# Optimization experiments

Measured on AMD Instinct MI355X. Metric: run time of the kernel, lower is better.

The kernel has to match this reference:

```python
"""Bidirectional hybrid encoder trunk: 4 interleaved pre-norm residual layers.

Layer i uses token mixer (i mod 2):
  even layers -> windowed grouped-query attention (|t-s| <= 128), learned per-head
                 sink logit, ALiBi distance penalty, computed in banded 128-blocks
  odd layers  -> multi-head latent attention (DeepSeek-V3 style: low-rank q and kv
                 latents, decoupled shared rotary key), dense bidirectional,
                 swept in 128-query blocks
Every layer is followed by a dense SwiGLU FFN; one final RMSNorm.

Inputs:  x (BATCH, SEQ, D_MODEL) float32, positions (BATCH, SEQ) int32, weights.
Output:  (BATCH, SEQ, D_MODEL).
"""
import math
import jax, jax.numpy as jnp
from jax import lax
import numpy as np

D_MODEL = 1024
BATCH = 8
SEQ = 2048
DEPTH = 4

N_MIXERS = 2
N_A = (DEPTH + 1) // 2
N_B = DEPTH // 2

A_HEADS = 16
A_KV_HEADS = 4
A_GROUP = A_HEADS // A_KV_HEADS
A_HEAD_DIM = 64
A_QKV = A_HEADS * A_HEAD_DIM + 2 * A_KV_HEADS * A_HEAD_DIM
WINDOW = 128
BLK = 128

B_HEADS = 16
Q_LORA = 384
KV_LORA = 256
NOPE_DIM = 64
ROPE_DIM = 32
V_DIM = 64
B_IN = Q_LORA + KV_LORA + ROPE_DIM
ROPE_THETA = 10000.0

D_FF = int(math.ceil(8 * D_MODEL / 3 / 256) * 256)

EPS = 1e-6
NEG = -1e30


def _rmsnorm(x, g):
    x32 = x.astype(jnp.float32)
    y = x32 * lax.rsqrt(jnp.mean(x32 * x32, axis=-1, keepdims=True) + EPS)
    return (y * g.astype(jnp.float32)).astype(x.dtype)


def _alibi_slopes(n):
    return jnp.asarray(2.0 ** (-8.0 * np.arange(1, n + 1) / n), dtype=jnp.float32)


def _band(t, nb):
    pad = [(0, 0), (BLK, BLK)] + [(0, 0)] * (t.ndim - 2)
    tp = jnp.pad(t, pad).reshape((t.shape[0], nb + 2, BLK) + t.shape[2:])
    return jnp.concatenate([tp[:, :-2], tp[:, 1:-1], tp[:, 2:]], axis=2)


def _windowed_gqa(h, pos, w_qkv, sink, w_o):
    B, S, _ = h.shape
    nb = S // BLK
    qkv = h @ w_qkv
    q, k, v = jnp.split(qkv, [A_HEADS * A_HEAD_DIM, A_HEADS * A_HEAD_DIM + A_KV_HEADS * A_HEAD_DIM], axis=-1)
    q = q.reshape(B, nb, BLK, A_KV_HEADS, A_GROUP, A_HEAD_DIM) * (A_HEAD_DIM ** -0.5)
    kb = _band(k.reshape(B, S, A_KV_HEADS, A_HEAD_DIM), nb)
    vb = _band(v.reshape(B, S, A_KV_HEADS, A_HEAD_DIM), nb)
    qi = jnp.arange(nb)[:, None] * BLK + jnp.arange(BLK)[None, :]
    ki = (jnp.arange(nb)[:, None] - 1) * BLK + jnp.arange(3 * BLK)[None, :]
    mask = (jnp.abs(qi[:, :, None] - ki[:, None, :]) <= WINDOW) & (ki >= 0)[:, None, :] & (ki < S)[:, None, :]
    qpos = pos.reshape(B, nb, BLK)
    kpos = _band(pos, nb)
    dist = jnp.abs(qpos[:, :, :, None] - kpos[:, :, None, :]).astype(jnp.float32)
    slopes = _alibi_slopes(A_HEADS).reshape(A_KV_HEADS, A_GROUP)
    scores = jnp.einsum('bnqkgd,bnskd->bnkgqs', q, kb).astype(jnp.float32)
    scores = scores - slopes[None, None, :, :, None, None] * dist[:, :, None, None]
    scores = jnp.where(mask[None, :, None, None], scores, NEG)
    sink_col = jnp.broadcast_to(sink.astype(jnp.float32).reshape(1, 1, A_KV_HEADS, A_GROUP, 1, 1),
                                scores.shape[:-1] + (1,))
    p = jax.nn.softmax(jnp.concatenate([scores, sink_col], axis=-1), axis=-1)[..., :-1]
    out = jnp.einsum('bnkgqs,bnskd->bnqkgd', p.astype(vb.dtype), vb)
    return out.reshape(B, S, A_HEADS * A_HEAD_DIM) @ w_o


def _rope(t, pos):
    half = ROPE_DIM // 2
    inv_freq = ROPE_THETA ** (-jnp.arange(half, dtype=jnp.float32) * 2.0 / ROPE_DIM)
    ang = pos.astype(jnp.float32)[:, :, None] * inv_freq[None, None, :]
    cos = jnp.cos(ang)[:, :, None, :]
    sin = jnp.sin(ang)[:, :, None, :]
    t32 = t.astype(jnp.float32)
    t1, t2 = t32[..., :half], t32[..., half:]
    return jnp.concatenate([t1 * cos - t2 * sin, t1 * sin + t2 * cos], axis=-1).astype(t.dtype)


def _mla(h, pos, w_in, g_q, g_kv, w_uq, w_ukv, w_o):
    B, S, _ = h.shape
    nb = S // BLK
    lat = h @ w_in
    cq, ckv, k_rope = jnp.split(lat, [Q_LORA, Q_LORA + KV_LORA], axis=-1)
    cq = _rmsnorm(cq, g_q)
    ckv = _rmsnorm(ckv, g_kv)
    q = (cq @ w_uq).reshape(B, S, B_HEADS, NOPE_DIM + ROPE_DIM)
    kv = (ckv @ w_ukv).reshape(B, S, B_HEADS, NOPE_DIM + V_DIM)
    q_nope, q_rope = q[..., :NOPE_DIM], q[..., NOPE_DIM:]
    k_nope, v = kv[..., :NOPE_DIM], kv[..., NOPE_DIM:]
    q_rope = _rope(q_rope, pos)
    k_rope = _rope(k_rope[:, :, None, :], pos)
    k = jnp.concatenate([k_nope, jnp.broadcast_to(k_rope, (B, S, B_HEADS, ROPE_DIM))], axis=-1)
    q = jnp.concatenate([q_nope, q_rope], axis=-1) * ((NOPE_DIM + ROPE_DIM) ** -0.5)
    qb = q.reshape(B, nb, BLK, B_HEADS, NOPE_DIM + ROPE_DIM).transpose(1, 0, 2, 3, 4)

    def attend(qblk):
        s = jnp.einsum('bqhd,bkhd->bhqk', qblk, k).astype(jnp.float32)
        p = jax.nn.softmax(s, axis=-1)
        return jnp.einsum('bhqk,bkhd->bqhd', p.astype(v.dtype), v)

    o = lax.map(attend, qb)
    o = o.transpose(1, 0, 2, 3, 4).reshape(B, S, B_HEADS * V_DIM)
    return o @ w_o


def _swiglu(h, w_gu, w_down):
    g, u = jnp.split(h @ w_gu, 2, axis=-1)
    return (jax.nn.silu(g) * u) @ w_down


def setup_inputs(seed: int = 0) -> dict:
    key = jax.random.key(seed)
    ks = jax.random.split(key, 20)

    def w(k, shape, fan_in):
        return jax.random.normal(k, shape, jnp.float32) * (fan_in ** -0.5)

    def gain(k, shape):
        return 1.0 + 0.02 * jax.random.normal(k, shape, jnp.float32)

    x = jax.random.normal(ks[0], (BATCH, SEQ, D_MODEL), jnp.float32)
    offset = jax.random.randint(ks[1], (BATCH, 1), 0, 1024, dtype=jnp.int32)
    positions = offset + jnp.arange(SEQ, dtype=jnp.int32)[None, :]
    return {
        "x": x,
        "positions": positions,
        "norm_mix": gain(ks[2], (DEPTH, D_MODEL)),
        "norm_ffn": gain(ks[3], (DEPTH, D_MODEL)),
        "a_w_qkv": w(ks[4], (N_A, D_MODEL, A_QKV), D_MODEL),
        "a_sink": 0.5 * jax.random.normal(ks[5], (N_A, A_HEADS), jnp.float32),
        "a_w_o": w(ks[6], (N_A, A_HEADS * A_HEAD_DIM, D_MODEL), A_HEADS * A_HEAD_DIM),
        "b_w_in": w(ks[7], (N_B, D_MODEL, B_IN), D_MODEL),
        "b_g_q": gain(ks[8], (N_B, Q_LORA)),
        "b_g_kv": gain(ks[9], (N_B, KV_LORA)),
        "b_w_uq": w(ks[10], (N_B, Q_LORA, B_HEADS * (NOPE_DIM + ROPE_DIM)), Q_LORA),
        "b_w_ukv": w(ks[11], (N_B, KV_LORA, B_HEADS * (NOPE_DIM + V_DIM)), KV_LORA),
        "b_w_o": w(ks[12], (N_B, B_HEADS * V_DIM, D_MODEL), B_HEADS * V_DIM),
        "ffn_w_gu": w(ks[13], (DEPTH, D_MODEL, 2 * D_FF), D_MODEL),
        "ffn_w_down": w(ks[14], (DEPTH, D_FF, D_MODEL), D_FF),
        "final_norm": gain(ks[15], (D_MODEL,)),
    }


def reference(x, positions, norm_mix, norm_ffn, a_w_qkv, a_sink, a_w_o, b_w_in, b_g_q, b_g_kv,
              b_w_uq, b_w_ukv, b_w_o, ffn_w_gu, ffn_w_down, final_norm):
    h = x
    for i in range(DEPTH):
        j = i // N_MIXERS
        hn = _rmsnorm(h, norm_mix[i])
        if i % N_MIXERS == 0:
            mix = _windowed_gqa(hn, positions, a_w_qkv[j], a_sink[j], a_w_o[j])
        else:
            mix = _mla(hn, positions, b_w_in[j], b_g_q[j], b_g_kv[j], b_w_uq[j], b_w_ukv[j], b_w_o[j])
        h = h + mix.astype(h.dtype)
        h = h + _swiglu(_rmsnorm(h, norm_ffn[i]), ffn_w_gu[i], ffn_w_down[i]).astype(h.dtype)
    return _rmsnorm(h, final_norm)
```

## Files before the change

### kernel.hip

```cpp
#include <hip/hip_runtime.h>
#include <hip/hip_cooperative_groups.h>
#include <cstdio>
#include <cstdint>
namespace cg = cooperative_groups;

#define LAS __attribute__((address_space(3)))
typedef unsigned short bf16_t;
typedef short bf16x8 __attribute__((ext_vector_type(8)));
typedef short s16x4 __attribute__((ext_vector_type(4)));
typedef float f32x4 __attribute__((ext_vector_type(4)));
typedef float f32x16 __attribute__((ext_vector_type(16)));
typedef unsigned u32x4 __attribute__((ext_vector_type(4)));
typedef unsigned u32x2 __attribute__((ext_vector_type(2)));
typedef int i32x4 __attribute__((ext_vector_type(4)));

constexpr int NB = 8, SEQ = 2048, DM = 1024, T = NB * SEQ;
constexpr int AQKV = 1536, BIN = 672, BINP = 768, QL = 384, KVL = 256, UQ = 1536, UKV = 2048, DFF = 2816, GU = 2 * DFF;
constexpr float EPSN = 1e-6f;
constexpr float LOG2E = 1.4426950408889634f;

constexpr size_t MiB = 1u << 20;
constexpr size_t SZ_WQKV = (size_t)AQKV * DM * 2, SZ_WO = (size_t)DM * DM * 2, SZ_WIN = (size_t)BINP * DM * 2, SZ_WUQ = (size_t)UQ * QL * 2,
                 SZ_WUKV = (size_t)UKV * KVL * 2, SZ_WGU = (size_t)GU * DM * 2, SZ_WDN = (size_t)DM * DFF * 2;
constexpr size_t WS_WQKV = 1 * MiB;
// ... 101 lines not shown
            for (int m = 0; m < 4; ++m)
#pragma unroll
                for (int n = 0; n < 2; ++n) acc[a][b][m][n] = (f32x4){0.f, 0.f, 0.f, 0.f};
    }
    bf16x8 At[4][2], B0[2][2], B1[2][2];
    const char* cA = (const char*)g.A + (size_t)cur.pm * tstepA; const char* cB = (const char*)g.Bt + (size_t)cur.pn * tstepB;
    PG8_STAGE(PG8_SB(0, 0), cB, voffB); PG8_STAGE(PG8_SB(0, 1), cB + hstepB, voffB); PG8_STAGE(PG8_SA(0, 0), cA, voffA); PG8_STAGE(PG8_SA(0, 1), cA + hstepA, voffA);
    if (wr == 1) PG8_BAR;
    PG8_WAIT_V(2); PG8_BAR;
    PG8_STAGE(PG8_SB(1, 0), cB + kstep, voffB); PG8_STAGE(PG8_SA(1, 0), cA + kstep, voffA); PG8_STAGE(PG8_SB(1, 1), cB + hstepB + kstep, voffB);
    PG8_WAIT_V(6); PG8_BAR;
    for (;;) {
        const bool has_next = S.next(ui + 1, nxt);
        const char* nA = has_next ? (const char*)g.A + (size_t)nxt.pm * tstepA : cA; const char* nB = has_next ? (const char*)g.Bt + (size_t)nxt.pn * tstepB : cB;
#pragma unroll 1
        for (int t = 0; t < nt; t += 2) {
            const bool last = (t == nt - 2);
            const char* a1 = cA + (size_t)(t + 1) * kstep;
            const char* a2 = last ? nA : cA + (size_t)(t + 2) * kstep; const char* b2 = last ? nB : cB + (size_t)(t + 2) * kstep;
            const char* a3 = a2 + kstep; const char* b3 = b2 + kstep;
            PG8_LDB(B0, 0, 0); PG8_LDB(B1, 0, 1); PG8_SCHED; PG8_LDA(At, 0, 0); PG8_STAGE(PG8_SA(1, 1), a1 + hstepA, voffA);
            PG8_WAIT_V(8); PG8_WAIT_L(0); PG8_BAR; PG8_MMA(0, 0, At, B0); PG8_MMA(0, 1, At, B1); PG8_BAR; PG8_SCHED;
            PG8_LDA(At, 0, 1); PG8_STAGE(PG8_SB(0, 0), b2, voffB); PG8_STAGE(PG8_SB(0, 1), b2 + hstepB, voffB); PG8_STAGE(PG8_SA(0, 0), a2, voffA);
            PG8_WAIT_V(8); PG8_WAIT_L(0); PG8_BAR; PG8_MMA(1, 0, At, B0); PG8_MMA(1, 1, At, B1); PG8_BAR; PG8_SCHED;
            PG8_LDB(B0, 1, 0); PG8_LDB(B1, 1, 1); PG8_SCHED; PG8_LDA(At, 1, 0); PG8_STAGE(PG8_SA(0, 1), a2 + hstepA, voffA);
            PG8_WAIT_V(8); PG8_WAIT_L(0); PG8_BAR; PG8_MMA(0, 0, At, B0); PG8_MMA(0, 1, At, B1); PG8_BAR; PG8_SCHED;
            PG8_LDA(At, 1, 1); PG8_STAGE(PG8_SB(1, 0), b3, voffB); PG8_STAGE(PG8_SB(1, 1), b3 + hstepB, voffB); PG8_STAGE(PG8_SA(1, 0), a3, voffA);
            PG8_WAIT_V(8); PG8_WAIT_L(0); PG8_BAR; PG8_MMA(1, 0, At, B0); PG8_MMA(1, 1, At, B1); PG8_BAR; PG8_SCHED;
        }
        if constexpr (ALIGN_EPI) { if (wr == 0) PG8_BAR; }
        { const int l2 = tid_from_wave(wave_s) & 63; E(acc, cur, wr, wc, l2 & 15, l2 >> 4); }
        if (!has_next) break;
        if constexpr (Epi::ACC_INIT) { const int l3 = tid_from_wave(wave_s) & 63; E.init(acc, nxt, wr, wc, l3 & 15, l3 >> 4); }
        else {
#pragma unroll
        for (int a = 0; a < 2; ++a)
#pragma unroll
            for (int b = 0; b < 2; ++b)
#pragma unroll
                for (int m = 0; m < 4; ++m)
#pragma unroll
                    for (int n = 0; n < 2; ++n) acc[a][b][m][n] = (f32x4){0.f, 0.f, 0.f, 0.f};
        }
        cur = nxt; cA = nA; cB = nB; ++ui;
        if constexpr (ALIGN_EPI) { if (wr == 1) PG8_BAR; }
    }
    PG8_WAIT_V(0);
    if constexpr (!ALIGN_EPI) { if (wr == 0) PG8_BAR; }
    PG8_BAR;
#undef PG8_SA
#undef PG8_SB
#undef PG8_STAGE
#undef PG8_LDA
#undef PG8_LDB
#undef PG8_MMA
#undef PG8_WAIT_V
#undef PG8_WAIT_L
#undef PG8_BAR
#undef PG8_SCHED
}
}

typedef f32x4 AccT[2][2][4][2];
struct RowScale { const float* ssq; int stride, off, n4; float inv_dim; };
__device__ __forceinline__ void load_rstd(float (&rs)[2][4], const RowScale& R, int row0, int fq) {
#pragma unroll
    for (int ai = 0; ai < 2; ++ai)
#pragma unroll
        for (int m = 0; m < 4; ++m) {
            const int row = row0 + ai * 128 + m * 16;
            f32x4 v = (f32x4){0.f, 0.f, 0.f, 0.f};
            if (fq < R.n4) v = *(const f32x4*)(R.ssq + (size_t)row * R.stride + R.off + 4 * fq);
            float s = (v[0] + v[1]) + (v[2] + v[3]);
            s += xor_lane<16>(s); s = xhalf_sum(s);
            rs[ai][m] = rsqrtf(s * R.inv_dim + EPSN);
        }
}
__device__ __forceinline__ float dot4(f32x4 v) { return (v[0] * v[0] + v[1] * v[1]) + (v[2] * v[2] + v[3] * v[3]); }

struct EpiBf16S {
    static constexpr bool PERM = true, ACC_INIT = false;
    bf16_t* O; int ldc; RowScale R; int scale_tiles; float scale0;
    __device__ __forceinline__ void operator()(const AccT& acc, const pg8::Unit& u, int wr, int wc, int fr, int fq) const {
        const int row0 = u.pm * 256 + wr * 64 + fr;
        float rs[2][4]; load_rstd(rs, R, row0, fq);
        const float sc = (u.pn < scale_tiles) ? scale0 : 1.f;
        const int col0 = u.pn * 256 + wc * 32 + 8 * fq;
#pragma unroll
        for (int ai = 0; ai < 2; ++ai)
#pragma unroll
            for (int m = 0; m < 4; ++m) { bf16_t* rowp = O + (size_t)(row0 + ai * 128 + m * 16) * ldc + col0; const float f = rs[ai][m] * sc;
#pragma unroll
                for (int bj = 0; bj < 2; ++bj) { const f32x4 v0 = acc[ai][bj][m][0] * f, v1 = acc[ai][bj][m][1] * f;
                    u32x4 w; w.x = cvt_pk_bf16(v0[0], v0[1]); w.y = cvt_pk_bf16(v0[2], v0[3]); w.z = cvt_pk_bf16(v1[0], v1[1]); w.w = cvt_pk_bf16(v1[2], v1[3]);
                    *(u32x4*)(rowp + bj * 128) = w; } }
    }
};

struct EpiQkvA {
    static constexpr bool PERM = true, ACC_INIT = false;
    bf16_t* Q; bf16_t* Kc; bf16_t* Vc; RowScale R; float scale0;
    __device__ __forceinline__ void operator()(const AccT& acc, const pg8::Unit& u, int wr, int wc, int fr, int fq) const {
        const int row0 = u.pm * 256 + wr * 64 + fr;
        float rs[2][4]; load_rstd(rs, R, row0, fq);
        const float sc = (u.pn < 4) ? scale0 : 1.f;
#pragma unroll
        for (int ai = 0; ai < 2; ++ai)
#pragma unroll
            for (int m = 0; m < 4; ++m) { const int row = row0 + ai * 128 + m * 16; const int b = row >> 11, key = row & 2047; const float f = rs[ai][m] * sc;
#pragma unroll
                for (int bj = 0; bj < 2; ++bj) { const f32x4 v0 = acc[ai][bj][m][0] * f, v1 = acc[ai][bj][m][1] * f;
                    u32x4 w; w.x = cvt_pk_bf16(v0[0], v0[1]); w.y = cvt_pk_bf16(v0[2], v0[3]); w.z = cvt_pk_bf16(v1[0], v1[1]); w.w = cvt_pk_bf16(v1[2], v1[3]);
                    const int cc = bj * 128 + wc * 32 + 8 * fq, kvh = cc >> 6, e6 = cc & 63;
                    bf16_t* dst;
                    if (u.pn < 4) dst = Q + (size_t)row * AQKV + u.pn * 256 + cc;
                    else if (u.pn == 4) dst = Kc + ((size_t)((b * 4 + kvh) * 8 + (e6 >> 3)) * SEQ + key) * 8;
                    else dst = Vc + ((size_t)((b * 4 + kvh) * 2 + (e6 >> 5)) * SEQ + key) * 32 + (e6 & 31);
                    *(u32x4*)dst = w; } }
    }
};
struct EpiKvB {
    static constexpr bool PERM = true, ACC_INIT = false;
    bf16_t* Kc; bf16_t* Vc; RowScale R;
    __device__ __forceinline__ void operator()(const AccT& acc, const pg8::Unit& u, int wr, int wc, int fr, int fq) const {
        const int row0 = u.pm * 256 + wr * 64 + fr;
        float rs[2][4]; load_rstd(rs, R, row0, fq);
        const int cc = wc * 32 + 8 * fq;
#pragma unroll
        for (int ai = 0; ai < 2; ++ai)
#pragma unroll
            for (int m = 0; m < 4; ++m) { const int row = row0 + ai * 128 + m * 16; const int b = row >> 11, key = row & 2047; const float f = rs[ai][m];
#pragma unroll
                for (int bj = 0; bj < 2; ++bj) { const f32x4 v0 = acc[ai][bj][m][0] * f, v1 = acc[ai][bj][m][1] * f;
                    u32x4 w; w.x = cvt_pk_bf16(v0[0], v0[1]); w.y = cvt_pk_bf16(v0[2], v0[3]); w.z = cvt_pk_bf16(v1[0], v1[1]); w.w = cvt_pk_bf16(v1[2], v1[3]);
                    const int h = u.pn * 2 + bj;
                    bf16_t* dst;
                    if (wc < 2) dst = Kc + ((size_t)((b * 16 + h) * 8 + (cc >> 3)) * SEQ + key) * 8;
                    else dst = Vc + ((size_t)((b * 16 + h) * 2 + ((cc - 64) >> 5)) * SEQ + key) * 32 + ((cc - 64) & 31);
                    *(u32x4*)dst = w; } }
    }
};
__device__ __forceinline__ float silu_mul(float g, float u) { return g * __builtin_amdgcn_rcpf(1.f + __expf(-g)) * u; }
struct EpiSwiglu {
    static constexpr bool PERM = true, ACC_INIT = false;
    bf16_t* O; RowScale R;
    __device__ __forceinline__ void operator()(const AccT& acc, const pg8::Unit& u, int wr, int wc, int fr, int fq) const {
        const int row0 = u.pm * 256 + wr * 64 + fr;
        float rs[2][4]; load_rstd(rs, R, row0, fq);
        const int col0 = u.pn * 128 + wc * 32 + 8 * fq;
#pragma unroll
        for (int ai = 0; ai < 2; ++ai)
#pragma unroll
            for (int m = 0; m < 4; ++m) { bf16_t* rowp = O + (size_t)(row0 + ai * 128 + m * 16) * DFF + col0; const float f = rs[ai][m];
                const f32x4 g0 = acc[ai][0][m][0] * f, g1 = acc[ai][0][m][1] * f, u0 = acc[ai][1][m][0] * f, u1 = acc[ai][1][m][1] * f;
                u32x4 w; w.x = cvt_pk_bf16(silu_mul(g0[0], u0[0]), silu_mul(g0[1], u0[1])); w.y = cvt_pk_bf16(silu_mul(g0[2], u0[2]), silu_mul(g0[3], u0[3]));
                w.z = cvt_pk_bf16(silu_mul(g1[0], u1[0]), silu_mul(g1[1], u1[1])); w.w = cvt_pk_bf16(silu_mul(g1[2], u1[2]), silu_mul(g1[3], u1[3]));
                *(u32x4*)rowp = w; }
    }
};
struct EpiResid {
    static constexpr bool PERM = true, ACC_INIT = true;
    bf16_t* hb; float* ssq;
    __device__ __forceinline__ void init(AccT& acc, const pg8::Unit& u, int wr, int wc, int fr, int fq) const {
        const int row0 = u.pm * 256 + wr * 64 + fr; const int col0 = u.pn * 256 + wc * 32 + 8 * fq;
#pragma unroll
        for (int ai = 0; ai < 2; ++ai)
#pragma unroll
            for (int m = 0; m < 4; ++m) { const bf16_t* rp = hb + (size_t)(row0 + ai * 128 + m * 16) * DM + col0;
#pragma unroll
                for (int bj = 0; bj < 2; ++bj) { const u32x4 o = *(const u32x4*)(rp + bj * 128);
                    acc[ai][bj][m][0] = (f32x4){__uint_as_float(o.x << 16), __uint_as_float(o.x & 0xffff0000u), __uint_as_float(o.y << 16), __uint_as_float(o.y & 0xffff0000u)};
                    acc[ai][bj][m][1] = (f32x4){__uint_as_float(o.z << 16), __uint_as_float(o.z & 0xffff0000u), __uint_as_float(o.w << 16), __uint_as_float(o.w & 0xffff0000u)}; } }
    }
    __device__ __forceinline__ void operator()(const AccT& acc, const pg8::Unit& u, int wr, int wc, int fr, int fq) const {
        const int row0 = u.pm * 256 + wr * 64 + fr; const int col0 = u.pn * 256 + wc * 32 + 8 * fq;
#pragma unroll
        for (int ai = 0; ai < 2; ++ai)
#pragma unroll
            for (int m = 0; m < 4; ++m) { const int row = row0 + ai * 128 + m * 16; bf16_t* rp = hb + (size_t)row * DM + col0; float ss = 0.f;
#pragma unroll
                for (int bj = 0; bj < 2; ++bj) { const f32x4 v0 = acc[ai][bj][m][0], v1 = acc[ai][bj][m][1];
                    ss += dot4(v0) + dot4(v1);
                    u32x4 w; w.x = cvt_pk_bf16(v0[0], v0[1]); w.y = cvt_pk_bf16(v0[2], v0[3]); w.z = cvt_pk_bf16(v1[0], v1[1]); w.w = cvt_pk_bf16(v1[2], v1[3]);
                    *(u32x4*)(rp + bj * 128) = w; }
                ss += xor_lane<16>(ss); ss = xhalf_sum(ss);
                if (fq == 0) ssq[(size_t)row * 16 + u.pn * 4 + wc] = ss; }
    }
};
struct EpiLat {
    static constexpr bool PERM = false, ACC_INIT = false;
    bf16_t* lat; float* ssql; bf16_t* kr; const float* cosT; const float* sinT; RowScale R;
    __device__ __forceinline__ void operator()(const AccT& acc, const pg8::Unit& u, int wr, int wc, int fr, int fq) const {
        const int row0 = u.pm * 256 + wr * 64 + fr; const int col0 = u.pn * 256 + wc * 32 + 4 * fq;
        float rs[2][4]; load_rstd(rs, R, row0, fq);
#pragma unroll
        for (int ai = 0; ai < 2; ++ai)
#pragma unroll
            for (int m = 0; m < 4; ++m) { const int row = row0 + ai * 128 + m * 16; const float f = rs[ai][m];
#pragma unroll
                for (int bj = 0; bj < 2; ++bj) { float ss = 0.f;
#pragma unroll
                    for (int n = 0; n < 2; ++n) { const f32x4 v = acc[ai][bj][m][n] * f; ss += dot4(v); u32x2 w; w.x = cvt_pk_bf16(v[0], v[1]); w.y = cvt_pk_bf16(v[2], v[3]);
                        *(u32x2*)(lat + (size_t)row * BINP + col0 + bj * 128 + n * 16) = w; }
                    ss += xor_lane<16>(ss); ss = xhalf_sum(ss);
                    if (fq == 0) ssql[(size_t)row * 24 + u.pn * 8 + bj * 4 + wc] = ss; }
                if (u.pn == 2 && wc == 0) { const f32x4 t1 = acc[ai][1][m][0] * f, t2 = acc[ai][1][m][1] * f;
                    const f32x4 c = *(const f32x4*)(cosT + (size_t)row * 16 + 4 * fq), s = *(const f32x4*)(sinT + (size_t)row * 16 + 4 * fq);
                    const f32x4 o1 = t1 * c - t2 * s, o2 = t1 * s + t2 * c; u32x2 w1, w2; w1.x = cvt_pk_bf16(o1[0], o1[1]); w1.y = cvt_pk_bf16(o1[2], o1[3]); w2.x = cvt_pk_bf16(o2[0], o2[1]); w2.y = cvt_pk_bf16(o2[2], o2[3]);
                    const int b = row >> 11, key = row & 2047; bf16_t* kd = kr + ((size_t)(b * 4 + (fq >> 1)) * SEQ + key) * 8 + 4 * (fq & 1); *(u32x2*)kd = w1; *(u32x2*)(kd + (size_t)2 * SEQ * 8) = w2; } }
    }
};
struct EpiUq {
    static constexpr bool PERM = false, ACC_INIT = false;
    bf16_t* qm; const float* cosT; const float* sinT; RowScale R; float qscale;
    __device__ __forceinline__ void operator()(const AccT& acc, const pg8::Unit& u, int wr, int wc, int fr, int fq) const {
        const int row0 = u.pm * 256 + wr * 64 + fr; const int col0 = u.pn * 256 + wc * 32 + 4 * fq;
        float rs[2][4]; load_rstd(rs, R, row0, fq);
        const int G0 = u.pn * 8 + wc; const bool rp0 = (G0 % 3) == 2, rp1 = ((G0 + 4) % 3) == 2;
#pragma unroll
        for (int ai = 0; ai < 2; ++ai)
#pragma unroll
            for (int m = 0; m < 4; ++m) { const int row = row0 + ai * 128 + m * 16; const float f = rs[ai][m] * qscale;
                f32x4 c = (f32x4){1.f, 1.f, 1.f, 1.f}, s = (f32x4){0.f, 0.f, 0.f, 0.f};
                if (rp0 || rp1) { c = *(const f32x4*)(cosT + (size_t)row * 16 + 4 * fq); s = *(const f32x4*)(sinT + (size_t)row * 16 + 4 * fq); }
#pragma unroll
                for (int bj = 0; bj < 2; ++bj) { f32x4 v0 = acc[ai][bj][m][0] * f, v1 = acc[ai][bj][m][1] * f;
                    if (bj == 0 ? rp0 : rp1) { const f32x4 a = v0 * c - v1 * s, b = v0 * s + v1 * c; v0 = a; v1 = b; }
                    u32x2 w0, w1; w0.x = cvt_pk_bf16(v0[0], v0[1]); w0.y = cvt_pk_bf16(v0[2], v0[3]); w1.x = cvt_pk_bf16(v1[0], v1[1]); w1.y = cvt_pk_bf16(v1[2], v1[3]);
                    bf16_t* p = qm + (size_t)row * UQ + col0 + bj * 128; *(u32x2*)p = w0; *(u32x2*)(p + 16) = w1; } }
    }
};

__device__ __forceinline__ s16x4 vtr(const LAS unsigned char* p) { typedef short v4i16_t __attribute__((ext_vector_type(4))); return __builtin_bit_cast(s16x4, __builtin_amdgcn_ds_read_tr16_b64_v4i16((LAS v4i16_t*)p)); }

template <int DQK, bool WIN>
__device__ __forceinline__ void attn_unit(LAS unsigned char* lds, const bf16_t* __restrict__ Qp, int ldq, const bf16_t* __restrict__ Kp, int ldk, const bf16_t* __restrict__ KRp,
                                          const bf16_t* __restrict__ Vp, int ldv, bf16_t* Op, int ldo, const int* __restrict__ posb, int q0, float slope2, float sink2, const int wave_s) {
    constexpr int KS = DQK * 2 + 16, KBYTES = 64 * KS, VOFF = 2 * KBYTES, VBYTES = 8192, NKS = DQK / 16;
    const int tid = tid_from_wave(wave_s);
    const int lane = tid & 63, r32 = lane & 31, hh = lane >> 5;
    const int wid = __builtin_amdgcn_readfirstlane(tid >> 6);
    const int qw0 = q0 + wid * 32;
    int kbeg = 0, kend = SEQ;
    if (WIN) { kbeg = q0 - 128 < 0 ? 0 : q0 - 128; kend = q0 + 384 > SEQ ? SEQ : q0 + 384; }
    const int NT = (kend - kbeg) >> 6;
    bf16x8 qf[NKS];
#pragma unroll
    for (int ks = 0; ks < NKS; ++ks) qf[ks] = *(const bf16x8*)(Qp + (size_t)(qw0 + r32) * ldq + ks * 16 + hh * 8);
    const int skey = tid >> 3, sc8 = tid & 7;
    const bf16_t* kg = Kp + (size_t)(kbeg + skey) * ldk + sc8 * 8;
    const bf16_t* vg = Vp + (size_t)(kbeg + skey) * ldv + sc8 * 8;
    const int kl = skey * KS + sc8 * 16;
    const int vl = VOFF + ((skey >> 3) * 2 + (sc8 >> 2)) * 512 + (skey & 7) * 64 + (sc8 & 3) * 16;
    const bf16_t* krg = KRp + (size_t)(kbeg + (tid >> 2)) * 32 + (tid & 3) * 8;
    const int krl = (tid >> 2) * KS + 128 + (tid & 3) * 16;
    const bool has_kr = (DQK == 96) && (tid < 256);
    u32x4 kreg, vreg, krreg = (u32x4){0u, 0u, 0u, 0u};
    kreg = *(const u32x4*)kg; vreg = *(const u32x4*)vg; if (has_kr) krreg = *(const u32x4*)krg;
    *(LAS u32x4*)(lds + kl) = kreg; *(LAS u32x4*)(lds + vl) = vreg; if (has_kr) *(LAS u32x4*)(lds + krl) = krreg;
    __syncthreads();
    float mrun = WIN ? sink2 : -1e30f, lrun = (WIN && hh == 0) ? 1.f : 0.f;
    f32x16 o0, o1;
#pragma unroll
    for (int i = 0; i < 16; ++i) { o0[i] = 0.f; o1[i] = 0.f; }
    const int qi = qw0 + r32; int qpos = 0; if (WIN) qpos = posb[qi];
    const int vlane = (4 * hh + ((lane & 15) >> 2)) * 64 + ((lane >> 4) & 1) * 32 + (lane & 3) * 8;
    for (int t = 0; t < NT; ++t) {
        const int buf = t & 1;
        if (t + 1 < NT) { kreg = *(const u32x4*)(kg + (size_t)(t + 1) * 64 * ldk); vreg = *(const u32x4*)(vg + (size_t)(t + 1) * 64 * ldv); if (has_kr) krreg = *(const u32x4*)(krg + (size_t)(t + 1) * 64 * 32); }
        const int k0 = kbeg + 64 * t;
        const bool active = !WIN || (k0 + 63 >= qw0 - 128 && k0 <= qw0 + 31 + 128);
        if (active) {
            const LAS unsigned char* Kb = lds + buf * KBYTES + r32 * KS + hh * 16;
            f32x16 s0, s1;
#pragma unroll
            for (int i = 0; i < 16; ++i) { s0[i] = 0.f; s1[i] = 0.f; }
#pragma unroll
            for (int ks = 0; ks < NKS; ++ks) {
                const bf16x8 a0 = *(const LAS bf16x8*)(Kb + ks * 32);
                const bf16x8 a1 = *(const LAS bf16x8*)(Kb + 32 * KS + ks * 32);
                s0 = __builtin_amdgcn_mfma_f32_32x32x16_bf16(a0, qf[ks], s0, 0, 0, 0);
                s1 = __builtin_amdgcn_mfma_f32_32x32x16_bf16(a1, qf[ks], s1, 0, 0, 0);
            }
            if (WIN) {
#pragma unroll
                for (int gq = 0; gq < 4; ++gq) {
                    const int kb0 = k0 + 8 * gq + 4 * hh;
                    const i32x4 kp0 = *(const i32x4*)(posb + kb0), kp1 = *(const i32x4*)(posb + kb0 + 32);
#pragma unroll
                    for (int e = 0; e < 4; ++e) { const int i = 4 * gq + e; const int d0 = kb0 + e - qi, d1 = d0 + 32;
                        const int p0 = kp0[e] - qpos, p1 = kp1[e] - qpos;
                        const float f0 = (float)(p0 < 0 ? -p0 : p0), f1 = (float)(p1 < 0 ? -p1 : p1);
                        s0[i] = (d0 >= -128 && d0 <= 128) ? (s0[i] - slope2 * f0) : -1e30f;
                        s1[i] = (d1 >= -128 && d1 <= 128) ? (s1[i] - slope2 * f1) : -1e30f; }
                }
            }
            float mx = fmaxf(s0[0], s1[0]);
#pragma unroll
            for (int i = 1; i < 16; ++i) mx = fmaxf(mx, fmaxf(s0[i], s1[i]));
            mx = xhalf_max(mx);
            const float mnew = fmaxf(mrun, mx);
            const float alpha = __builtin_amdgcn_exp2f(mrun - mnew);
            mrun = mnew;
            float ps = 0.f;
#pragma unroll
            for (int i = 0; i < 16; ++i) { s0[i] = __builtin_amdgcn_exp2f(s0[i] - mnew); s1[i] = __builtin_amdgcn_exp2f(s1[i] - mnew); ps += s0[i] + s1[i]; }
            lrun = lrun * alpha + ps;
#pragma unroll
            for (int i = 0; i < 16; ++i) { o0[i] *= alpha; o1[i] *= alpha; }
// ... 134 lines not shown
            __builtin_amdgcn_sched_barrier(0);
            float rm1;
#pragma unroll
            for (int j = 0; j < 4; ++j) o0 = __builtin_amdgcn_mfma_f32_32x32x16_bf16(AT_VF(vl0, vh0, j), pk0[j], o0, 0, 0, 0);
#pragma unroll
            for (int j = 0; j < 4; ++j) o1 = __builtin_amdgcn_mfma_f32_32x32x16_bf16(AT_VF(vl1, vh1, j), pk0[j], o1, 0, 0, 0);
            AT_ROWMAX(s1a, s1b, rm1);
#pragma unroll
            for (int g = 0; g < 8; ++g) { __builtin_amdgcn_sched_group_barrier(0x008, 1, 0); __builtin_amdgcn_sched_group_barrier(0x002, 3, 0); }
            __builtin_amdgcn_sched_barrier(0);
            AT_RESCALE(s1a, s1b, rm1, false);
#pragma unroll
            for (int j = 0; j < 4; ++j) { vl0[j] = vtr(vb + (4 + j) * 1024); vh0[j] = vtr(vb + (4 + j) * 1024 + 512); }
            __builtin_amdgcn_sched_barrier(0);
            bf16x8 pk1[4];
            AT_EXPPACK(s1a, s1b, pk1);
#pragma unroll
            for (int j = 0; j < 4; ++j) { vl1[j] = vtr(vb + 8192 + (4 + j) * 1024); vh1[j] = vtr(vb + 8192 + (4 + j) * 1024 + 512); }
            __builtin_amdgcn_sched_barrier(0);
#pragma unroll
            for (int j = 0; j < 4; ++j) o0 = __builtin_amdgcn_mfma_f32_32x32x16_bf16(AT_VF(vl0, vh0, j), pk1[j], o0, 0, 0, 0);
#pragma unroll
            for (int j = 0; j < 4; ++j) o1 = __builtin_amdgcn_mfma_f32_32x32x16_bf16(AT_VF(vl1, vh1, j), pk1[j], o1, 0, 0, 0);
#undef AT_ROWMAX
#undef AT_RESCALE
#undef AT_EXPPACK
#undef AT_VF
            } else {
            const LAS unsigned char* Kb = lds + so + hh * 2048 + r32 * 16;
            const LAS unsigned char* vb = lds + so + KB + vlane;
            bf16x8 kf[2 * NKS];
            bool have = false;
#pragma unroll
            for (int h = 0; h < 2; ++h) {
                if (WIN && !(k0 + 64 * h + 63 >= qw0 - 128 && k0 + 64 * h <= qw0 + 159 && k0 + 64 * h < kend)) { have = false; continue; }
                if (!have) {
#pragma unroll
                    for (int ks = 0; ks < NKS; ++ks) { kf[2 * ks] = *(const LAS bf16x8*)(Kb + ks * 4096 + h * 1024); kf[2 * ks + 1] = *(const LAS bf16x8*)(Kb + ks * 4096 + h * 1024 + 512); }
                }
                __builtin_amdgcn_sched_barrier(0);
                f32x16 sa, sb;
#pragma unroll
                for (int ks = 0; ks < NKS; ++ks) {
                    sa = __builtin_amdgcn_mfma_f32_32x32x16_bf16(kf[2 * ks], qf[ks], ks == 0 ? negm : sa, 0, 0, 0);
                    sb = __builtin_amdgcn_mfma_f32_32x32x16_bf16(kf[2 * ks + 1], qf[ks], ks == 0 ? negm : sb, 0, 0, 0);
                }
                __builtin_amdgcn_sched_barrier(0);
                s16x4 vl0[4], vh0[4], vl1[4], vh1[4];
#pragma unroll
                for (int j = 0; j < 4; ++j) { const int s16 = 4 * h + j; vl0[j] = vtr(vb + s16 * 1024); vh0[j] = vtr(vb + s16 * 1024 + 512); }
                __builtin_amdgcn_sched_barrier(0);
                if (WIN) {
                    const int kh0 = k0 + 64 * h;
                    const bool full = (kh0 >= qw0 - 97) && (kh0 + 63 <= qw0 + 128) && (kh0 + 63 < SEQ);
                    const LAS unsigned char* pb = lds + POSOFF + (kh0 - kbeg + 4 * hh) * 4;
#pragma unroll
                    for (int gq = 0; gq < 4; ++gq) {
                        const f32x4 kpa = *(const LAS f32x4*)(pb + (8 * gq) * 4), kpb = *(const LAS f32x4*)(pb + (32 + 8 * gq) * 4);
                        const int d0 = kh0 + 8 * gq + 4 * hh - qi + 128;
#pragma unroll
                        for (int e = 0; e < 4; ++e) { const int i = 4 * gq + e;
                            const float va = fmaf(-slope2, fabsf(kpa[e] - qposf), sa[i]), vb2 = fmaf(-slope2, fabsf(kpb[e] - qposf), sb[i]);
                            sa[i] = (full || (unsigned)(d0 + e) <= (unsigned)dmax) ? va : -1e30f;
                            sb[i] = (full || (unsigned)(d0 + 32 + e) <= (unsigned)dmax) ? vb2 : -1e30f; }
                    }
                }
                float rm = __builtin_fmaxf(sa[0], sb[0]);
#pragma unroll
                for (int i = 1; i < 16; ++i) rm = __builtin_fmaxf(__builtin_fmaxf(rm, sa[i]), sb[i]);
                rm = xhalf_max(rm);
                const bool first = !WIN && (t == 0) && (h == 0);
                if (first || __any(rm > 8.f)) {
                    const float dl = first ? rm : fmaxf(rm, 0.f);
                    mref += dl;
                    const float al = first ? 1.f : __builtin_amdgcn_exp2f(-dl);
                    lrun *= al;
#pragma unroll
                    for (int i = 0; i < 16; ++i) { negm[i] = -mref; o0[i] *= al; o1[i] *= al; sa[i] -= dl; sb[i] -= dl; }
                }
                float ps0 = 0.f, ps1 = 0.f;
#pragma unroll
                for (int i = 0; i < 16; ++i) { sa[i] = __builtin_amdgcn_exp2f(sa[i]); sb[i] = __builtin_amdgcn_exp2f(sb[i]); ps0 += sa[i]; ps1 += sb[i]; }
                lrun += ps0 + ps1;
                bf16x8 pk[4];
#pragma unroll
                for (int j = 0; j < 4; ++j) { u32x4 w; const int b = 8 * (j & 1);
                    if (j < 2) { w.x = cvt_pk_bf16(sa[b], sa[b + 1]); w.y = cvt_pk_bf16(sa[b + 2], sa[b + 3]); w.z = cvt_pk_bf16(sa[b + 4], sa[b + 5]); w.w = cvt_pk_bf16(sa[b + 6], sa[b + 7]); }
                    else { w.x = cvt_pk_bf16(sb[b], sb[b + 1]); w.y = cvt_pk_bf16(sb[b + 2], sb[b + 3]); w.z = cvt_pk_bf16(sb[b + 4], sb[b + 5]); w.w = cvt_pk_bf16(sb[b + 6], sb[b + 7]); }
                    pk[j] = __builtin_bit_cast(bf16x8, w); }
#pragma unroll
                for (int j = 0; j < 4; ++j) { const int s16 = 4 * h + j; vl1[j] = vtr(vb + 8192 + s16 * 1024); vh1[j] = vtr(vb + 8192 + s16 * 1024 + 512); }
                if (h == 0 && (!WIN || (k0 + 127 >= qw0 - 128 && k0 + 64 <= qw0 + 159 && k0 + 64 < kend))) {
#pragma unroll
                    for (int ks = 0; ks < NKS; ++ks) { kf[2 * ks] = *(const LAS bf16x8*)(Kb + ks * 4096 + 1024); kf[2 * ks + 1] = *(const LAS bf16x8*)(Kb + ks * 4096 + 1536); }
                    have = true;
                }
                __builtin_amdgcn_sched_barrier(0);
#pragma unroll
                for (int j = 0; j < 4; ++j) {
                    const bf16x8 v0 = (bf16x8){vl0[j][0], vl0[j][1], vl0[j][2], vl0[j][3], vh0[j][0], vh0[j][1], vh0[j][2], vh0[j][3]};
                    o0 = __builtin_amdgcn_mfma_f32_32x32x16_bf16(v0, pk[j], o0, 0, 0, 0);
                }
#pragma unroll
                for (int j = 0; j < 4; ++j) {
                    const bf16x8 v1 = (bf16x8){vl1[j][0], vl1[j][1], vl1[j][2], vl1[j][3], vh1[j][0], vh1[j][1], vh1[j][2], vh1[j][3]};
                    o1 = __builtin_amdgcn_mfma_f32_32x32x16_bf16(v1, pk[j], o1, 0, 0, 0);
                }
            }
                    }
        }
        so = so >= 2 * SB ? 0 : so + SB;
    }
    so_io = so;
    __builtin_amdgcn_s_setprio(0);
    AT_WAIT_L0(); AT_BAR();
    const float inv = 1.f / xhalf_sum(lrun);
    bf16_t* orow = Op + (size_t)qi * ldo + 8 * hh;
#pragma unroll
    for (int gp = 0; gp < 2; ++gp)
#pragma unroll
        for (int dh = 0; dh < 2; ++dh) {
            const int ga = 2 * gp, gb = 2 * gp + 1;
            unsigned ax, ay, bx2, by2;
            if (dh == 0) { ax = cvt_pk_bf16(o0[4 * ga] * inv, o0[4 * ga + 1] * inv); ay = cvt_pk_bf16(o0[4 * ga + 2] * inv, o0[4 * ga + 3] * inv); bx2 = cvt_pk_bf16(o0[4 * gb] * inv, o0[4 * gb + 1] * inv); by2 = cvt_pk_bf16(o0[4 * gb + 2] * inv, o0[4 * gb + 3] * inv); }
            else { ax = cvt_pk_bf16(o1[4 * ga] * inv, o1[4 * ga + 1] * inv); ay = cvt_pk_bf16(o1[4 * ga + 2] * inv, o1[4 * ga + 3] * inv); bx2 = cvt_pk_bf16(o1[4 * gb] * inv, o1[4 * gb + 1] * inv); by2 = cvt_pk_bf16(o1[4 * gb + 2] * inv, o1[4 * gb + 3] * inv); }
            const auto rx = __builtin_amdgcn_permlane32_swap(ax, bx2, false, false);
            const auto ry = __builtin_amdgcn_permlane32_swap(ay, by2, false, false);
            u32x4 w; w.x = rx[0]; w.y = ry[0]; w.z = rx[1]; w.w = ry[1];
            *(u32x4*)(orow + 32 * dh + 16 * gp) = w;
        }
#undef AT_STAGE_U
}


__device__ __forceinline__ void attn_win_cu(LAS unsigned char* lds, const bf16_t* __restrict__ Qp, int ldq, const bf16_t* __restrict__ Kc, const bf16_t* __restrict__ Vc, bf16_t* Op, int ldo,
                                            const float* __restrict__ posfb, int R0, int hbase, const float* __restrict__ sinkp, const int wave_s) {
    constexpr int VOFFW = 65536, POSW = 132096, NKS = 4;
    const int tid = tid_from_wave(wave_s);
    const int lane = tid & 63, r32 = lane & 31, hh = lane >> 5;
    const int wid = __builtin_amdgcn_readfirstlane(tid >> 6);
    const int kbase = R0 - 128;
    AT_WAIT_V(0);
#pragma unroll
    for (int g = 0; g < 8; ++g) { int k = kbase + 64 * g + lane; k = k < 0 ? 0 : (k >= SEQ ? SEQ - 1 : k);
        AT_DMA(Kc + ((size_t)wid * SEQ + k) * 8, lds + wid * 8192 + g * 1024); }
#pragma unroll
    for (int pce = 0; pce < 8; ++pce) { const int id = wid * 8 + pce, dh = id >> 5, blk = id & 31; int k = kbase + 16 * blk + (lane >> 2); k = k < 0 ? 0 : (k >= SEQ ? SEQ - 1 : k);
        AT_DMA(Vc + (size_t)dh * SEQ * 32 + (size_t)k * 32 + (lane & 3) * 8, lds + VOFFW + dh * 32768 + blk * 1024); }
    { int k = kbase + tid; k = k < 0 ? 0 : (k >= SEQ ? SEQ - 1 : k); *(LAS float*)(lds + POSW + tid * 4) = posfb[k]; }
    const int h = hbase + (wid >> 1);
    const float slope2 = exp2f(-0.5f * (float)(h + 1)) * LOG2E, sink2 = sinkp[h] * LOG2E;
    const int vlane = (4 * hh + ((lane & 15) >> 2)) * 64 + ((lane >> 4) & 1) * 32 + (lane & 3) * 8;
    AT_WAIT_V(0); AT_WAIT_L0(); AT_BAR();
    bf16x8 qf[NKS], qn[NKS];
#pragma unroll
    for (int ks = 0; ks < NKS; ++ks) qn[ks] = *(const bf16x8*)(Qp + (size_t)(R0 + 32 * (wid & 1) + r32) * ldq + (wid >> 1) * 64 + ks * 16 + hh * 8);
#pragma unroll 1
    for (int i = 0; i < 4; ++i) {
        const int qw0 = R0 + 64 * i + 32 * (wid & 1), qi = qw0 + r32;
        const int dmax = (SEQ - 1 - qi + 128) < 256 ? (SEQ - 1 - qi + 128) : 256;
#pragma unroll
        for (int ks = 0; ks < NKS; ++ks) qf[ks] = qn[ks];
        if (i < 3) {
#pragma unroll
            for (int ks = 0; ks < NKS; ++ks) qn[ks] = *(const bf16x8*)(Qp + (size_t)(qi + 64) * ldq + (wid >> 1) * 64 + ks * 16 + hh * 8);
        }
        const float qposf = *(const LAS float*)(lds + POSW + (qi - kbase) * 4);
        float mref = sink2, lrun = (hh == 0) ? 1.f : 0.f;
        f32x16 o0, o1, negm;
#pragma unroll
        for (int e = 0; e < 16; ++e) { o0[e] = 0.f; o1[e] = 0.f; negm[e] = -mref; }
        int hlo = i; if (kbase < 0 && hlo < 2) hlo = 2;
        int hhi = i + 4; { const int lim = (SEQ - 1 - kbase) >> 6; if (hhi > lim) hhi = lim; }
        bf16x8 kf[2 * NKS];
        { const LAS unsigned char* Kb0 = lds + hh * 8192 + (64 * hlo + r32) * 16;
#pragma unroll
          for (int ks = 0; ks < NKS; ++ks) { kf[2 * ks] = *(const LAS bf16x8*)(Kb0 + ks * 16384); kf[2 * ks + 1] = *(const LAS bf16x8*)(Kb0 + ks * 16384 + 512); } }
#pragma unroll 1
        for (int hf = hlo; hf <= hhi; ++hf) {
            const int kh0 = kbase + 64 * hf;
            const LAS unsigned char* Kb = lds + hh * 8192 + (64 * hf + r32) * 16;
            const LAS unsigned char* vb = lds + VOFFW + (4 * hf) * 1024 + vlane;
            s16x4 vl0[4], vh0[4], vl1[4], vh1[4];
#pragma unroll
            for (int j = 0; j < 4; ++j) { vl0[j] = vtr(vb + j * 1024); vh0[j] = vtr(vb + j * 1024 + 512); }
            __builtin_amdgcn_sched_barrier(0);
            f32x16 sa, sb;
#pragma unroll
            for (int ks = 0; ks < NKS; ++ks) {
                sa = __builtin_amdgcn_mfma_f32_32x32x16_bf16(kf[2 * ks], qf[ks], ks == 0 ? negm : sa, 0, 0, 0);
                sb = __builtin_amdgcn_mfma_f32_32x32x16_bf16(kf[2 * ks + 1], qf[ks], ks == 0 ? negm : sb, 0, 0, 0);
            }
#pragma unroll
            for (int j = 0; j < 4; ++j) { vl1[j] = vtr(vb + 32768 + j * 1024); vh1[j] = vtr(vb + 32768 + j * 1024 + 512); }
            if (hf < hhi) {
#pragma unroll
                for (int ks = 0; ks < NKS; ++ks) { kf[2 * ks] = *(const LAS bf16x8*)(Kb + 1024 + ks * 16384); kf[2 * ks + 1] = *(const LAS bf16x8*)(Kb + 1024 + ks * 16384 + 512); }
            }
            __builtin_amdgcn_sched_barrier(0);
            {
                const bool full = (kh0 >= qw0 - 97) && (kh0 + 63 <= qw0 + 128);
                const LAS unsigned char* pb = lds + POSW + (64 * hf + 4 * hh) * 4;
#pragma unroll
                for (int gq = 0; gq < 4; ++gq) {
                    const f32x4 kpa = *(const LAS f32x4*)(pb + (8 * gq) * 4), kpb = *(const LAS f32x4*)(pb + (32 + 8 * gq) * 4);
                    const int d0 = kh0 + 8 * gq + 4 * hh - qi + 128;
#pragma unroll
                    for (int e = 0; e < 4; ++e) { const int ii = 4 * gq + e;
                        const float va = fmaf(-slope2, fabsf(kpa[e] - qposf), sa[ii]), vb2 = fmaf(-slope2, fabsf(kpb[e] - qposf), sb[ii]);
                        sa[ii] = (full || (unsigned)(d0 + e) <= (unsigned)dmax) ? va : -1e30f;
                        sb[ii] = (full || (unsigned)(d0 + 32 + e) <= (unsigned)dmax) ? vb2 : -1e30f; }
                }
            }
            float rm = __builtin_fmaxf(sa[0], sb[0]);
#pragma unroll
            for (int e = 1; e < 16; ++e) rm = __builtin_fmaxf(__builtin_fmaxf(rm, sa[e]), sb[e]);
            rm = xhalf_max(rm);
            if (__any(rm > 8.f)) {
                const float dl = fmaxf(rm, 0.f); mref += dl; const float al = __builtin_amdgcn_exp2f(-dl); lrun *= al;
#pragma unroll
                for (int e = 0; e < 16; ++e) { negm[e] = -mref; o0[e] *= al; o1[e] *= al; sa[e] -= dl; sb[e] -= dl; }
                asm volatile("" : "+v"(negm));
            }
            float ps0 = 0.f, ps1 = 0.f;
#pragma unroll
            for (int e = 0; e < 16; ++e) { sa[e] = __builtin_amdgcn_exp2f(sa[e]); sb[e] = __builtin_amdgcn_exp2f(sb[e]); ps0 += sa[e]; ps1 += sb[e]; }
            lrun += ps0 + ps1;
            bf16x8 pk[4];
#pragma unroll
            for (int j = 0; j < 4; ++j) { u32x4 w; const int b = 8 * (j & 1);
                if (j < 2) { w.x = cvt_pk_bf16(sa[b], sa[b + 1]); w.y = cvt_pk_bf16(sa[b + 2], sa[b + 3]); w.z = cvt_pk_bf16(sa[b + 4], sa[b + 5]); w.w = cvt_pk_bf16(sa[b + 6], sa[b + 7]); }
                else { w.x = cvt_pk_bf16(sb[b], sb[b + 1]); w.y = cvt_pk_bf16(sb[b + 2], sb[b + 3]); w.z = cvt_pk_bf16(sb[b + 4], sb[b + 5]); w.w = cvt_pk_bf16(sb[b + 6], sb[b + 7]); }
                pk[j] = __builtin_bit_cast(bf16x8, w); }
#pragma unroll
            for (int j = 0; j < 4; ++j) {
                const bf16x8 v0 = (bf16x8){vl0[j][0], vl0[j][1], vl0[j][2], vl0[j][3], vh0[j][0], vh0[j][1], vh0[j][2], vh0[j][3]};
                o0 = __builtin_amdgcn_mfma_f32_32x32x16_bf16(v0, pk[j], o0, 0, 0, 0);
            }
#pragma unroll
            for (int j = 0; j < 4; ++j) {
                const bf16x8 v1 = (bf16x8){vl1[j][0], vl1[j][1], vl1[j][2], vl1[j][3], vh1[j][0], vh1[j][1], vh1[j][2], vh1[j][3]};
                o1 = __builtin_amdgcn_mfma_f32_32x32x16_bf16(v1, pk[j], o1, 0, 0, 0);
            }
        }
        const float inv = 1.f / xhalf_sum(lrun);
        bf16_t* orow = Op + (size_t)qi * ldo + (wid >> 1) * 64 + 8 * hh;
#pragma unroll
        for (int gp = 0; gp < 2; ++gp)
#pragma unroll
            for (int dh = 0; dh < 2; ++dh) {
                const int ga = 2 * gp, gb = 2 * gp + 1;
                unsigned ax, ay, bx2, by2;
                if (dh == 0) { ax = cvt_pk_bf16(o0[4 * ga] * inv, o0[4 * ga + 1] * inv); ay = cvt_pk_bf16(o0[4 * ga + 2] * inv, o0[4 * ga + 3] * inv); bx2 = cvt_pk_bf16(o0[4 * gb] * inv, o0[4 * gb + 1] * inv); by2 = cvt_pk_bf16(o0[4 * gb + 2] * inv, o0[4 * gb + 3] * inv); }
                else { ax = cvt_pk_bf16(o1[4 * ga] * inv, o1[4 * ga + 1] * inv); ay = cvt_pk_bf16(o1[4 * ga + 2] * inv, o1[4 * ga + 3] * inv); bx2 = cvt_pk_bf16(o1[4 * gb] * inv, o1[4 * gb + 1] * inv); by2 = cvt_pk_bf16(o1[4 * gb + 2] * inv, o1[4 * gb + 3] * inv); }
                const auto rx = __builtin_amdgcn_permlane32_swap(ax, bx2, false, false);
                const auto ry = __builtin_amdgcn_permlane32_swap(ay, by2, false, false);
                u32x4 w; w.x = rx[0]; w.y = ry[0]; w.z = rx[1]; w.w = ry[1];
                *(u32x4*)(orow + 32 * dh + 16 * gp) = w;
            }
    }
    AT_WAIT_L0(); AT_BAR();
}

__device__ __forceinline__ void tr_item64(const float* __restrict__ W, int N, int k0, int nsrc, const float* __restrict__ gs, bf16_t* WT, int ldk, int ndst, int lane) {
    const int rq = lane >> 4, kk = k0 + 16 * rq;
    f32x4 v[16];
    if (nsrc >= 0) {
#pragma unroll
        for (int i = 0; i < 16; ++i) v[i] = *(const f32x4*)(W + (size_t)(kk + i) * N + nsrc);
        if (gs) {
#pragma unroll
            for (int i4 = 0; i4 < 4; ++i4) { const f32x4 g4 = *(const f32x4*)(gs + kk + 4 * i4);
#pragma unroll
                for (int e = 0; e < 4; ++e) v[4 * i4 + e] = v[4 * i4 + e] * g4[e]; }
        }
    } else {
#pragma unroll
        for (int i = 0; i < 16; ++i) v[i] = (f32x4){0.f, 0.f, 0.f, 0.f};
    }
#pragma unroll
    for (int e = 0; e < 4; ++e) {
        u32x4 w0, w1;
        w0.x = cvt_pk_bf16(v[0][e], v[1][e]); w0.y = cvt_pk_bf16(v[2][e], v[3][e]); w0.z = cvt_pk_bf16(v[4][e], v[5][e]); w0.w = cvt_pk_bf16(v[6][e], v[7][e]);
        w1.x = cvt_pk_bf16(v[8][e], v[9][e]); w1.y = cvt_pk_bf16(v[10][e], v[11][e]); w1.z = cvt_pk_bf16(v[12][e], v[13][e]); w1.w = cvt_pk_bf16(v[14][e], v[15][e]);
        bf16_t* d = WT + (size_t)(ndst + e) * ldk + kk;
        *(u32x4*)d = w0; *(u32x4*)(d + 8) = w1;
    }
}

__device__ __constant__ double INV_FREQ[16] = {1.0, 0.5623413251903491, 0.31622776601683794, 0.1778279410038923, 0.1, 0.05623413251903491, 0.03162277660168379, 0.01778279410038923,
                                               0.01, 0.005623413251903491, 0.0031622776601683794, 0.0017782794100389228, 0.001, 0.0005623413251903491, 0.00031622776601683794, 0.00017782794100389227};
__device__ __forceinline__ void sincos_d(double x, float& sn, float& cs) {
    const double n = rint(x * 0.15915494309189535);
    double r = fma(-n, 6.283185307179586, x); r = fma(-n, 2.4492935982947064e-16, r);
    const double r2 = r * r; double s = 1.0, c = 1.0;
#pragma unroll
    for (int k = 12; k >= 1; --k) { s = 1.0 - r2 * (1.0 / (double)((2 * k) * (2 * k + 1))) * s; c = 1.0 - r2 * (1.0 / (double)((2 * k - 1) * (2 * k))) * c; }
    sn = (float)(r * s); cs = (float)c;
}


#define XB_TMO      128
#define XB_XCNT(j)  (256  + 64 * (j))
#define XB_XSUB(j)  (1280 + 64 * (j))
#define XB_XGEN(j)  (2304 + 64 * (j))
#define XB_TOP      3328
#define XB_TOPGEN   3392
#define XCD_BAR_WORDS 3456
#define XB_SPIN_CAP (1u << 18)
__device__ __forceinline__ unsigned xb_ld(unsigned* p)              { return __hip_atomic_load(p, __ATOMIC_RELAXED, __HIP_MEMORY_SCOPE_AGENT); }
__device__ __forceinline__ unsigned xb_add(unsigned* p, unsigned v) { return __hip_atomic_fetch_add(p, v, __ATOMIC_RELAXED, __HIP_MEMORY_SCOPE_AGENT); }
__device__ __forceinline__ unsigned xb_xcc_id() { return (unsigned)__builtin_amdgcn_s_getreg((3 << 11) | 20) & 0xFu; }
#define XB_SPIN(cond, bar) do { unsigned _sp = 0; while (cond) { __builtin_amdgcn_s_sleep(1); \
    if ((++_sp & 255u) == 0u) { if (xb_ld(&(bar)[XB_TMO])) break; if (_sp > XB_SPIN_CAP) { atomicAdd(&(bar)[XB_TMO], 1u); break; } } } } while (0)
struct XcdBarrier { unsigned* bar; unsigned x; volatile LAS unsigned* st; };
#define XB_T0(wave_s) ((wave_s) == 0 && __builtin_amdgcn_mbcnt_hi(~0u, __builtin_amdgcn_mbcnt_lo(~0u, 0u)) == 0u)
__device__ __forceinline__ XcdBarrier xcd_barrier_post(unsigned* bar, volatile LAS unsigned* st, const int wave_s) {
    XcdBarrier b; b.bar = bar; b.x = xb_xcc_id(); b.st = st;
    if (XB_T0(wave_s)) (void)xb_add(&bar[XB_XCNT(b.x)], 1u);
    return b;
}
__device__ __forceinline__ void xcd_barrier_complete(unsigned* bar, unsigned x, unsigned& nloc, unsigned& nx) {
    const unsigned G = gridDim.x * gridDim.y * gridDim.z;
    unsigned sum, cnt, mine, sp = 0u;
    for (;;) {
        sum = 0u; cnt = 0u; mine = 0u;
#pragma unroll
        for (unsigned j = 0; j < 16; ++j) { const unsigned c = xb_ld(&bar[XB_XCNT(j)]); sum += c; cnt += (c > 0u) ? 1u : 0u; mine = (j == x) ? c : mine; }
        if (sum == G) break;
        __builtin_amdgcn_s_sleep(1);
        if ((++sp & 255u) == 0u) { if (xb_ld(&bar[XB_TMO])) break; if (sp > XB_SPIN_CAP) { atomicAdd(&bar[XB_TMO], 1u); break; } }
    }
    nloc = mine > 0u ? mine : 1u; nx = cnt > 0u ? cnt : 1u;
}
__device__ __forceinline__ void xcd_local_barrier(const XcdBarrier& b, const int wave_s) {
    asm volatile("s_waitcnt vmcnt(0)" ::: "memory");
    __syncthreads();
    if (XB_T0(wave_s)) {
        unsigned* bar = b.bar;
        __builtin_amdgcn_s_waitcnt(0);
        const unsigned nloc = b.st[0];
        const unsigned old = xb_add(&bar[XB_XSUB(b.x)], 1u);
        const unsigned gen = old / nloc;
        if (old + 1u == (gen + 1u) * nloc) xb_add(&bar[XB_XGEN(b.x)], 1u);
        else XB_SPIN(xb_ld(&bar[XB_XGEN(b.x)]) == gen, bar);
        __builtin_amdgcn_fence(__ATOMIC_ACQUIRE, "agent");
        asm volatile("s_waitcnt vmcnt(0)" ::: "memory");
    }
    __syncthreads();
}
__device__ __forceinline__ void xcd_barrier(const XcdBarrier& b, const int wave_s) {
// ... 242 lines not shown
```

Before: 2.026 ms.

## Simplify windowed attention prefetching and fold RMS scale into SwiGLU exp2

Result: no change. 2.008 ms (-0.9%).

```diff
diff --git a/kernel.hip b/kernel.hip
--- a/kernel.hip
+++ b/kernel.hip
@@ -277,9 +277,12 @@
         for (int ai = 0; ai < 2; ++ai)
 #pragma unroll
             for (int m = 0; m < 4; ++m) { bf16_t* rowp = O + (size_t)(row0 + ai * 128 + m * 16) * DFF + col0; const float f = rs[ai][m];
-                const f32x4 g0 = acc[ai][0][m][0] * f, g1 = acc[ai][0][m][1] * f, u0 = acc[ai][1][m][0] * f, u1 = acc[ai][1][m][1] * f;
-                u32x4 w; w.x = cvt_pk_bf16(silu_mul(g0[0], u0[0]), silu_mul(g0[1], u0[1])); w.y = cvt_pk_bf16(silu_mul(g0[2], u0[2]), silu_mul(g0[3], u0[3]));
-                w.z = cvt_pk_bf16(silu_mul(g1[0], u1[0]), silu_mul(g1[1], u1[1])); w.w = cvt_pk_bf16(silu_mul(g1[2], u1[2]), silu_mul(g1[3], u1[3]));
+                const float c1 = -f * LOG2E, f2 = f * f;
+                const f32x4 g0 = acc[ai][0][m][0], g1 = acc[ai][0][m][1], u0 = acc[ai][1][m][0], u1 = acc[ai][1][m][1];
+#define SG_(g, u) (((g) * (u)) * (f2 * __builtin_amdgcn_rcpf(1.f + __builtin_amdgcn_exp2f((g) * c1))))
+                u32x4 w; w.x = cvt_pk_bf16(SG_(g0[0], u0[0]), SG_(g0[1], u0[1])); w.y = cvt_pk_bf16(SG_(g0[2], u0[2]), SG_(g0[3], u0[3]));
+                w.z = cvt_pk_bf16(SG_(g1[0], u1[0]), SG_(g1[1], u1[1])); w.w = cvt_pk_bf16(SG_(g1[2], u1[2]), SG_(g1[3], u1[3]));
+#undef SG_
                 *(u32x4*)rowp = w; }
     }
 };
@@ -720,35 +723,27 @@
     const float slope2 = exp2f(-0.5f * (float)(h + 1)) * LOG2E, sink2 = sinkp[h] * LOG2E;
     const int vlane = (4 * hh + ((lane & 15) >> 2)) * 64 + ((lane >> 4) & 1) * 32 + (lane & 3) * 8;
     AT_WAIT_V(0); AT_WAIT_L0(); AT_BAR();
-    bf16x8 qf[NKS], qn[NKS];
-#pragma unroll
-    for (int ks = 0; ks < NKS; ++ks) qn[ks] = *(const bf16x8*)(Qp + (size_t)(R0 + 32 * (wid & 1) + r32) * ldq + (wid >> 1) * 64 + ks * 16 + hh * 8);
 #pragma unroll 1
     for (int i = 0; i < 4; ++i) {
         const int qw0 = R0 + 64 * i + 32 * (wid & 1), qi = qw0 + r32;
         const int dmax = (SEQ - 1 - qi + 128) < 256 ? (SEQ - 1 - qi + 128) : 256;
-#pragma unroll
-        for (int ks = 0; ks < NKS; ++ks) qf[ks] = qn[ks];
-        if (i < 3) {
-#pragma unroll
-            for (int ks = 0; ks < NKS; ++ks) qn[ks] = *(const bf16x8*)(Qp + (size_t)(qi + 64) * ldq + (wid >> 1) * 64 + ks * 16 + hh * 8);
-        }
+        bf16x8 qf[NKS];
+#pragma unroll
+        for (int ks = 0; ks < NKS; ++ks) qf[ks] = *(const bf16x8*)(Qp + (size_t)qi * ldq + (wid >> 1) * 64 + ks * 16 + hh * 8);
         const float qposf = *(const LAS float*)(lds + POSW + (qi - kbase) * 4);
         float mref = sink2, lrun = (hh == 0) ? 1.f : 0.f;
         f32x16 o0, o1, negm;
 #pragma unroll
         for (int e = 0; e < 16; ++e) { o0[e] = 0.f; o1[e] = 0.f; negm[e] = -mref; }
-        int hlo = i; if (kbase < 0 && hlo < 2) hlo = 2;
-        int hhi = i + 4; { const int lim = (SEQ - 1 - kbase) >> 6; if (hhi > lim) hhi = lim; }
-        bf16x8 kf[2 * NKS];
-        { const LAS unsigned char* Kb0 = lds + hh * 8192 + (64 * hlo + r32) * 16;
-#pragma unroll
-          for (int ks = 0; ks < NKS; ++ks) { kf[2 * ks] = *(const LAS bf16x8*)(Kb0 + ks * 16384); kf[2 * ks + 1] = *(const LAS bf16x8*)(Kb0 + ks * 16384 + 512); } }
 #pragma unroll 1
-        for (int hf = hlo; hf <= hhi; ++hf) {
+        for (int hf = 0; hf < 8; ++hf) {
             const int kh0 = kbase + 64 * hf;
+            if (!(kh0 + 63 >= qw0 - 128 && kh0 <= qw0 + 159 && kh0 >= 0 && kh0 < SEQ)) continue;
             const LAS unsigned char* Kb = lds + hh * 8192 + (64 * hf + r32) * 16;
             const LAS unsigned char* vb = lds + VOFFW + (4 * hf) * 1024 + vlane;
+            bf16x8 kf[2 * NKS];
+#pragma unroll
+            for (int ks = 0; ks < NKS; ++ks) { kf[2 * ks] = *(const LAS bf16x8*)(Kb + ks * 16384); kf[2 * ks + 1] = *(const LAS bf16x8*)(Kb + ks * 16384 + 512); }
             s16x4 vl0[4], vh0[4], vl1[4], vh1[4];
 #pragma unroll
             for (int j = 0; j < 4; ++j) { vl0[j] = vtr(vb + j * 1024); vh0[j] = vtr(vb + j * 1024 + 512); }
@@ -761,10 +756,6 @@
             }
 #pragma unroll
             for (int j = 0; j < 4; ++j) { vl1[j] = vtr(vb + 32768 + j * 1024); vh1[j] = vtr(vb + 32768 + j * 1024 + 512); }
-            if (hf < hhi) {
-#pragma unroll
-                for (int ks = 0; ks < NKS; ++ks) { kf[2 * ks] = *(const LAS bf16x8*)(Kb + 1024 + ks * 16384); kf[2 * ks + 1] = *(const LAS bf16x8*)(Kb + 1024 + ks * 16384 + 512); }
-            }
             __builtin_amdgcn_sched_barrier(0);
             {
                 const bool full = (kh0 >= qw0 - 97) && (kh0 + 63 <= qw0 + 128);
```
